# Optimization experiments

Measured on AMD Instinct MI355X. Metric: run time of the kernel, lower is better.

Reference implementation:

```python
import math
import jax
import jax.numpy as jnp
from jax import lax

D_MODEL = 1024
BATCH = 2
SEQ = 8192
DEPTH = 4
DEC_BATCH = 1
DEC_SEQ = 16384

N_AB_LAYERS = (DEPTH + 1) // 2
N_CD_LAYERS = DEPTH // 2
D_FF = 4 * D_MODEL
MIX_WIDTH = 3 * D_MODEL // 2
NORM_EPS = 1e-5

RWKV_HEAD = 64
RWKV_WIDTH = D_MODEL // 2
RWKV_HEADS = RWKV_WIDTH // RWKV_HEAD
DECAY_LORA = 64
ICLR_LORA = 64
GATE_LORA = 128
RWKV_GN_EPS = 64e-5
A_IN = 3 * RWKV_WIDTH + 2 * DECAY_LORA + 2 * ICLR_LORA + GATE_LORA

SSM_HEAD = 64
SSM_WIDTH = D_MODEL
SSM_HEADS = SSM_WIDTH // SSM_HEAD
SSM_GROUPS = 2
SSM_STATE = 128
SSM_CONV = 4
SSM_CHUNK = 128
SSM_CONV_DIM = SSM_WIDTH + 2 * SSM_GROUPS * SSM_STATE
B_IN = SSM_WIDTH + SSM_CONV_DIM + 2 * SSM_HEADS
AB_IN = A_IN + B_IN

HG_HEADS = 8
HG_KDIM = 128
HG_VDIM = 64
HG_FDIM = HG_HEADS * HG_KDIM
HG_WIDTH = HG_HEADS * HG_VDIM
HG_CHUNK = 16
C_IN = 3 * HG_FDIM + 2 * HG_WIDTH

RET_HEADS = 4
RET_KDIM = 128
RET_VDIM = 256
RET_QK = RET_HEADS * RET_KDIM
RET_WIDTH = RET_HEADS * RET_VDIM
RET_CHUNK = 128
ROPE_BASE = 10000.0
D_IN = 2 * RET_QK + 2 * RET_WIDTH
CD_IN = C_IN + D_IN


def rms_norm(x, g, eps=NORM_EPS):
    xf = x.astype(jnp.float32)
    y = xf * lax.rsqrt(jnp.mean(xf * xf, axis=-1, keepdims=True) + eps)
    return (y * g.astype(jnp.float32)).astype(x.dtype)


def head_rms_norm(x, w, eps):
    xf = x.astype(jnp.float32)
    y = xf * lax.rsqrt(jnp.mean(xf * xf, axis=-1, keepdims=True) + eps)
    y = y.reshape(*x.shape[:-2], -1)
    return (y * w.astype(jnp.float32)).astype(x.dtype)


def head_group_norm(x, w, b, eps):
    xf = x.astype(jnp.float32)
    xc = xf - jnp.mean(xf, axis=-1, keepdims=True)
    y = xc * lax.rsqrt(jnp.mean(xc * xc, axis=-1, keepdims=True) + eps)
    y = y.reshape(*x.shape[:-2], -1)
    return (y * w.astype(jnp.float32) + b.astype(jnp.float32)).astype(x.dtype)


def l2_normalize(x, eps=1e-12):
    xf = x.astype(jnp.float32)
    n = jnp.sqrt(jnp.sum(xf * xf, axis=-1, keepdims=True))
    return (xf / jnp.maximum(n, eps)).astype(x.dtype)


def split_heads(t, n_heads, head_dim):
    return t.reshape(*t.shape[:-1], n_heads, head_dim)


def both_dirs(fwd, bwd):
    return jnp.concatenate([fwd, jnp.flip(bwd, axis=1)], axis=0)


def split_dirs(t):
    return both_dirs(t[:, :, 0], t[:, :, 1])


def merge_dirs(y):
    n = y.shape[0] // 2
    return y[:n] + jnp.flip(y[n:], axis=1)


def shift_prev(x):
    return jnp.pad(x, ((0, 0), (1, 0), (0, 0)))[:, :-1]


def shift_next(x):
    return jnp.pad(x, ((0, 0), (0, 1), (0, 0)))[:, 1:]


def centred_depthwise_conv(x, w, b):
    width = w.shape[0]
    left = width // 2
    T = x.shape[1]
    xp = jnp.pad(x, ((0, 0), (left, width - 1 - left), (0, 0)))
    y = b
    for j in range(width):
        y = y + xp[:, j:j + T] * w[j]
    return y


def rotary(x):
    T, half = x.shape[1], x.shape[-1] // 2
    inv_freq = ROPE_BASE ** (-jnp.arange(half, dtype=jnp.float32) / half)
    ang = jnp.arange(T, dtype=jnp.float32)[:, None] * inv_freq[None, :]
    cos = jnp.cos(ang)[:, None, :]
    sin = jnp.sin(ang)[:, None, :]
    xf = x.astype(jnp.float32)
    x1, x2 = xf[..., :half], xf[..., half:]
    return jnp.concatenate([x1 * cos - x2 * sin, x2 * cos + x1 * sin], axis=-1).astype(x.dtype)


def hgrn_lower_bounds(lb_param):
    p = jax.nn.softmax(lb_param.astype(jnp.float32), axis=1)
    return jnp.cumsum(p, axis=1) - p[:, :1]


def rwkv7_scan(r, w, k, v, kk, a):
    n, _, h, dh = r.shape

    def step(S, inp):
        r_t, w_t, k_t, v_t, kk_t, a_t = (t.astype(jnp.float32) for t in inp)
        sa = jnp.einsum("nhij,nhj->nhi", S, -kk_t)
        S = (S * w_t[:, :, None, :] + sa[:, :, :, None] * (kk_t * a_t)[:, :, None, :]
             + v_t[:, :, :, None] * k_t[:, :, None, :])
        return S, jnp.einsum("nhij,nhj->nhi", S, r_t)

    xs = tuple(jnp.moveaxis(t, 1, 0) for t in (r, w, k, v, kk, a))
    _, o = lax.scan(step, jnp.zeros((n, h, dh, dh), jnp.float32), xs)
    return jnp.moveaxis(o, 0, 1)


def ssd_chunk_scan(x, da, bm, cm):
    n, T, H, P = x.shape
    G, S = bm.shape[2], bm.shape[3]
    E, L = H // G, SSM_CHUNK
    nc = T // L
    x = x.reshape(n, nc, L, G, E, P)
    bm = bm.reshape(n, nc, L, G, S)
    cm = cm.reshape(n, nc, L, G, S)
    a_cs = jnp.cumsum(da.astype(jnp.float32).reshape(n, nc, L, G, E).transpose(0, 1, 3, 4, 2), axis=-1)
    causal = jnp.tril(jnp.ones((L, L), dtype=bool))
    seg = jnp.where(causal, a_cs[..., :, None] - a_cs[..., None, :], -jnp.inf)
    cb = jnp.einsum("nclgs,ncmgs->ncglm", cm, bm)
    y_diag = jnp.einsum("ncgelm,ncmgep->nclgep", cb[:, :, :, None] * jnp.exp(seg), x)
    states = jnp.einsum("nclgs,ncgel,nclgep->ncgeps", bm, jnp.exp(a_cs[..., -1:] - a_cs), x)
    chunk_decay = jnp.exp(a_cs[..., -1])

    def step(h, inp):
        st, dec = inp
        return h * dec[..., None, None] + st.astype(jnp.float32), h

    _, h_prev = lax.scan(step, jnp.zeros((n, G, E, P, S), jnp.float32),
                         (jnp.moveaxis(states, 1, 0), jnp.moveaxis(chunk_decay, 1, 0)))
    y_off = jnp.einsum("nclgs,ncgeps,ncgel->nclgep", cm, jnp.moveaxis(h_prev, 0, 1), jnp.exp(a_cs))
    return (y_diag + y_off).reshape(n, T, H, P)


def gla_chunk_scan(q, k, v, log_f):
    n, T, H, K = q.shape
    V, L = v.shape[-1], HG_CHUNK
    nc = T // L
    q = q.astype(jnp.float32).reshape(n, nc, L, H, K)
    k = k.astype(jnp.float32).reshape(n, nc, L, H, K)
    v = v.reshape(n, nc, L, H, V)
    b = jnp.cumsum(log_f.astype(jnp.float32).reshape(n, nc, L, H, K), axis=2)
    b_ref = b[:, :, L // 2:L // 2 + 1]
    causal = jnp.tril(jnp.ones((L, L), dtype=bool))
    attn = jnp.einsum("nclhk,ncmhk->nchlm", q * jnp.exp(b - b_ref), k * jnp.exp(b_ref - b))
    o_intra = jnp.einsum("nchlm,ncmhv->nclhv", jnp.where(causal, attn, 0.0), v)

    def step(S, inp):
        qc, kc, vc, dec = inp
        o = jnp.einsum("nlhk,nhkv->nlhv", qc, S)
        S = S * dec[..., None] + jnp.einsum("nlhk,nlhv->nhkv", kc, vc.astype(jnp.float32))
        return S, o

    xs = (jnp.moveaxis(q * jnp.exp(b), 1, 0),
          jnp.moveaxis(k * jnp.exp(b[:, :, -1:] - b), 1, 0),
          jnp.moveaxis(v, 1, 0),
          jnp.moveaxis(jnp.exp(b[:, :, -1]), 1, 0))
    _, o_inter = lax.scan(step, jnp.zeros((n, H, K, V), jnp.float32), xs)
    return (o_intra + jnp.moveaxis(o_inter, 0, 1)).reshape(n, T, H, V)


def retention_chunk_scan(q, k, v, log_gamma):
    n, T, H, K = q.shape
    V, L = v.shape[-1], RET_CHUNK
    nc = T // L
    q = q.astype(jnp.float32).reshape(n, nc, L, H, K)
    k = k.astype(jnp.float32).reshape(n, nc, L, H, K)
    v = v.reshape(n, nc, L, H, V)
    pos = jnp.arange(L, dtype=jnp.float32)
    rel = pos[:, None] - pos[None, :]
    intra_decay = jnp.exp(jnp.where(rel >= 0, rel * log_gamma[:, :, None, None], -jnp.inf))
    scores = jnp.einsum("nclhk,ncmhk->nchlm", q, k) * intra_decay[:, None]
    o_intra = jnp.einsum("nchlm,ncmhv->nclhv", scores, v)
    q_dec = q * jnp.exp((pos[:, None] + 1.0) * log_gamma[:, None, :])[:, None, :, :, None]
    k_dec = k * jnp.exp((L - 1.0 - pos)[:, None] * log_gamma[:, None, :])[:, None, :, :, None]
    chunk_decay = jnp.exp(L * log_gamma)

    def step(S, inp):
        qc, kc, vc = inp
        o = jnp.einsum("nlhk,nhkv->nlhv", qc, S)
        S = S * chunk_decay[:, :, None, None] + jnp.einsum("nlhk,nlhv->nhkv", kc, vc.astype(jnp.float32))
        return S, o

    xs = (jnp.moveaxis(q_dec, 1, 0), jnp.moveaxis(k_dec, 1, 0), jnp.moveaxis(v, 1, 0))
    _, o_inter = lax.scan(step, jnp.zeros((n, H, K, V), jnp.float32), xs)
    return (o_intra + jnp.moveaxis(o_inter, 0, 1)).reshape(n, T, H, V)


def rwkv7_mixer(u, mu, w0, w2, a0, a2, g2, k_k, k_a, r_k, gn_w, gn_b):
    bsz, T, _ = u.shape
    W = RWKV_WIDTH
    u = u + mu[0] * (shift_prev(u) - u) + mu[1] * (shift_next(u) - u)
    o1 = 3 * W
    o2 = o1 + 2 * DECAY_LORA
    o3 = o2 + 2 * ICLR_LORA
    r, k, v = u[..., :W], u[..., W:2 * W], u[..., 2 * W:o1]
    w_lo = u[..., o1:o2].reshape(bsz, T, 2, DECAY_LORA)
    a_lo = u[..., o2:o3].reshape(bsz, T, 2, ICLR_LORA)
    g = jax.nn.sigmoid(u[..., o3:]) @ g2
    w_raw = (w0 + jnp.einsum("btdr,drc->btdc", jnp.tanh(w_lo), w2)).astype(jnp.float32)
    decay = jnp.exp(-jnp.exp(-jax.nn.softplus(-w_raw) - 0.5))
    a = jax.nn.sigmoid(a0 + jnp.einsum("btdr,drc->btdc", a_lo, a2))
    kk = l2_normalize(split_heads(k * k_k, RWKV_HEADS, RWKV_HEAD))
    k_dir = k[:, :, None, :] * (1.0 + (a - 1.0) * k_a)
    rh = split_heads(r, RWKV_HEADS, RWKV_HEAD)
    vh = split_heads(v, RWKV_HEADS, RWKV_HEAD)
    o = rwkv7_scan(both_dirs(rh, rh),
                   split_dirs(split_heads(decay, RWKV_HEADS, RWKV_HEAD)),
                   split_dirs(split_heads(k_dir, RWKV_HEADS, RWKV_HEAD)),
                   both_dirs(vh, vh), both_dirs(kk, kk),
                   split_dirs(split_heads(a, RWKV_HEADS, RWKV_HEAD)))
    o = head_group_norm(merge_dirs(o), gn_w, gn_b, RWKV_GN_EPS)
    bonus = jnp.sum(rh * split_heads(k, RWKV_HEADS, RWKV_HEAD) * split_heads(r_k, RWKV_HEADS, RWKV_HEAD),
                    axis=-1, keepdims=True) * vh
    return ((o + bonus.reshape(bsz, T, W).astype(o.dtype)) * g).astype(u.dtype)


# ... rest of the reference not shown
```

## Files before the change

### kernel.hip

```cpp
#include <hip/hip_runtime.h>
#include <hip/hip_cooperative_groups.h>
#include <cstdio>
#include <cstdint>
namespace cg = cooperative_groups;

#define LAS __attribute__((address_space(3)))
typedef _Float16 h16;
typedef _Float16 h16x8 __attribute__((ext_vector_type(8)));
typedef _Float16 h16x4 __attribute__((ext_vector_type(4)));
typedef float f32x4 __attribute__((ext_vector_type(4)));

constexpr int D = 1024, FF = 4096, MIXW = 1536, MG = 16384;
constexpr int A_IN = 1920, B_IN = 2592, AB_IN = 4512, C_IN = 4096, D_IN = 3072, CD_IN = 7168;
constexpr int LDA_ = 2048, LDB_ = 2816, LDC_ = 4096, LDD_ = 3072;
constexpr int CH_R = 128, CH_M = 256, CH_H = 128, CH_T = 256;
constexpr int SUB = 8;
constexpr int NWAVES = 8, NTHR = 512;
constexpr int LDS_BYTES = 147456;
constexpr size_t MiB = 1u << 20;
constexpr size_t WS_ROT = 0, WS_DEC = 8 * MiB, WS_W = 10 * MiB, WS_HN = 43 * MiB, WS_MIX = 75 * MiB, WS_U = 123 * MiB, WS_ST = 251 * MiB, WS_O = 315 * MiB, WS_BAR = 347 * MiB, WS_END = 348 * MiB;
constexpr size_t W_IN1 = WS_W, W_IN2 = WS_W + 8 * MiB, W_OUT = WS_W + 14 * MiB, W_F1 = WS_W + 17 * MiB, W_F2 = WS_W + 25 * MiB;

struct Args { const float* in[32]; float* out; unsigned char* ws; };
enum { I_XP = 0, I_XS, I_LNMIX, I_LNFFN, I_LNFINAL, I_WOUT, I_W1, I_W2, I_ABW, I_MU, I_W0, I_RW2, I_A0, I_A2, I_G2, I_KK, I_KA, I_RK, I_GNW, I_GNB,
// ... 616 lines not shown
                for (int nt = 0; nt < 4; ++nt) acc[mt][nt] = (f32x4){0.f, 0.f, 0.f, 0.f};
#pragma unroll 1
            for (int jb = 0; jb <= ib; ++jb) {
                __syncthreads();
                if (jb == 0) mamba_stage_bc(C, Cs, false, 256 + g * 128, b, dir, c * 256 + 64 * ib);
                mamba_stage_bc(C, Bs, false, g * 128, b, dir, c * 256 + 64 * jb);
                mamba_stage_xt<false>(C, Xt, As, g, b, dir, c * 256 + 64 * jb, 0);
                __syncthreads();
                if (jb == 0) {
#pragma unroll
                    for (int ks = 0; ks < 4; ++ks) { h16x8 hf[4];
#pragma unroll
                        for (int nt = 0; nt < 4; ++nt) hf[nt] = *(const h16x8*)(Hg + (size_t)(16 * nt + fr) * 128 + ks * 32 + fq * 8);
#pragma unroll
                        for (int mt = 0; mt < 4; ++mt) { const h16x8 a = *(const LAS h16x8*)(Cs + (16 * mt + fr) * 136 + ks * 32 + fq * 8);
#pragma unroll
                            for (int nt = 0; nt < 4; ++nt) acc[mt][nt] = __builtin_amdgcn_mfma_f32_16x16x32_f16(a, hf[nt], acc[mt][nt], 0, 0, 0); } }
#pragma unroll
                    for (int mt = 0; mt < 4; ++mt)
#pragma unroll
                        for (int jj = 0; jj < 4; ++jj) { const float rs = __expf(As[w * 256 + 64 * ib + 16 * mt + fq * 4 + jj]);
#pragma unroll
                            for (int nt = 0; nt < 4; ++nt) acc[mt][nt][jj] *= rs; }
                }
                {
                    const int gm = w >> 1, gn = w & 1;
                    f32x4 g0 = (f32x4){0.f, 0.f, 0.f, 0.f}, g1 = (f32x4){0.f, 0.f, 0.f, 0.f};
#pragma unroll
                    for (int ks = 0; ks < 4; ++ks) { const h16x8 a = *(const LAS h16x8*)(Cs + (16 * gm + fr) * 136 + ks * 32 + fq * 8);
                        const h16x8 k0 = *(const LAS h16x8*)(Bs + (32 * gn + fr) * 136 + ks * 32 + fq * 8), k1 = *(const LAS h16x8*)(Bs + (32 * gn + 16 + fr) * 136 + ks * 32 + fq * 8);
                        g0 = __builtin_amdgcn_mfma_f32_16x16x32_f16(a, k0, g0, 0, 0, 0); g1 = __builtin_amdgcn_mfma_f32_16x16x32_f16(a, k1, g1, 0, 0, 0); }
#pragma unroll
                    for (int jj = 0; jj < 4; ++jj) { const int l = 16 * gm + fq * 4 + jj; Gs[l * 72 + 32 * gn + fr] = (h16)g0[jj]; Gs[l * 72 + 32 * gn + 16 + fr] = (h16)g1[jj]; }
                }
                __syncthreads();
#pragma unroll
                for (int ks = 0; ks < 2; ++ks) {
                    h16x8 bx[4];
#pragma unroll
                    for (int nt = 0; nt < 4; ++nt) bx[nt] = *(const LAS h16x8*)(Xt + (64 * w + 16 * nt + fr) * 72 + ks * 32 + fq * 8);
                    const LAS float* Am = As + w * 256 + 64 * jb + ks * 32 + fq * 8;
                    const f32x4 am0 = *(const LAS f32x4*)Am, am1 = *(const LAS f32x4*)(Am + 4);
                    const float am[8] = {am0.x, am0.y, am0.z, am0.w, am1.x, am1.y, am1.z, am1.w};
                    const int Mb = 64 * jb + ks * 32 + fq * 8;
#pragma unroll
                    for (int mt = 0; mt < 4; ++mt) { const int l = 16 * mt + fr, Lg = 64 * ib + l; const float Al = As[w * 256 + Lg];
                        const h16x8 gr = *(const LAS h16x8*)(Gs + l * 72 + ks * 32 + fq * 8); h16x8 a;
#pragma unroll
                        for (int e = 0; e < 8; ++e) a[e] = (h16)((Mb + e <= Lg) ? (float)gr[e] * __expf(Al - am[e]) : 0.f);
#pragma unroll
                        for (int nt = 0; nt < 4; ++nt) acc[mt][nt] = __builtin_amdgcn_mfma_f32_16x16x32_f16(a, bx[nt], acc[mt][nt], 0, 0, 0); }
                }
            }
#pragma unroll
            for (int mt = 0; mt < 4; ++mt)
#pragma unroll
                for (int jj = 0; jj < 4; ++jj) { const int Lg = 64 * ib + 16 * mt + fq * 4 + jj; const int p = c * 256 + Lg, t = dir ? T - 1 - p : p; h16* op = outp + ((size_t)b * T + t) * ldo + hd * 64 + fr;
#pragma unroll
                    for (int nt = 0; nt < 4; ++nt) op[16 * nt] = (h16)acc[mt][nt][jj]; }
        }
    }
}

template <int MX, int PASS>
__device__ __forceinline__ void diag_scan(Ctx& C) {
    constexpr int CH = MXC<MX>::CH, NH = MXC<MX>::NH, LDU = MXC<MX>::LDU;
    const int lane = C.lane, T = C.T, NC = T / CH, j = C.j;
    const int nunits = C.nseq * 2 * NC * NH;
    const h16* U = (const h16*)(C.ws + WS_U);
    const h16* BC = (const h16*)(C.ws + WS_U + 88 * MiB); const float* DT = (const float*)(C.ws + WS_U + 104 * MiB);
    const float* ROT = (const float*)(C.ws + WS_ROT);
    float* DEC = (float*)(C.ws + WS_DEC);
    LAS float* wl = (LAS float*)(C.lds + C.wave * 12288);
    for (int unit = C.gw; unit < nunits; unit += C.ngw) {
        const int hd = unit % NH; int r = unit / NH; const int c = r % NC; r /= NC; const int dir = r & 1, b = r >> 1;
        const int slotid = ((b * 2 + dir) * NC + c) * NH + hd;
        float* slot = (float*)(C.ws + WS_ST) + (size_t)slotid * 8192;
        float S[128];
        if (PASS == 1) {
#pragma unroll
            for (int q = 0; q < 128; ++q) S[q] = 0.f;
        } else {
#pragma unroll
            for (int q = 0; q < 128; ++q) S[q] = slot[q * 64 + lane];
        }
        float k0 = 0.f, k1 = 0.f, k2 = 0.f, k3 = 0.f, k4c = 0.f, gam = 1.f, dprod = 1.f, D0 = 1.f, D1 = 1.f;
        h16* outp; int ldo, ocol;
        if (MX == MX_MAMBA) { const int cc = hd * 64 + lane; const float* cw = IN(I_CONVW) + (size_t)j * 4 * 1536; k0 = cw[cc]; k1 = cw[1536 + cc]; k2 = cw[2 * 1536 + cc]; k3 = cw[3 * 1536 + cc]; k4c = IN(I_CONVB)[j * 1536 + cc];
            ocol = hd * 64 + lane; if (dir == 0) { outp = (h16*)(C.ws + WS_MIX) + 512; ldo = MIXW; } else { outp = (h16*)(C.ws + WS_O); ldo = 1024; } }
        else if (MX == MX_HGRN) {
            if (j == 1) { const float* lb = IN(I_HGLB); const int f0 = hd * 128 + lane;
                k0 = sigm(lb[(dir * 2 + 1) * 1024 + f0] - lb[(dir * 2 + 0) * 1024 + f0]); k1 = sigm(lb[(dir * 2 + 1) * 1024 + f0 + 64] - lb[(dir * 2 + 0) * 1024 + f0 + 64]); }
            ocol = hd * 64 + lane; if (dir == 0) { outp = (h16*)(C.ws + WS_MIX); ldo = MIXW; } else { outp = (h16*)(C.ws + WS_O); ldo = 512; } }
        else { gam = ret_gamma(C, dir, hd >> 2);
            ocol = hd * 64 + lane; if (dir == 0) { outp = (h16*)(C.ws + WS_MIX) + 512; ldo = MIXW; } else { outp = (h16*)(C.ws + WS_O); ldo = 1024; } }
#pragma unroll 1
        for (int sub = 0; sub < CH / SUB; ++sub) {
#pragma unroll
            for (int s = 0; s < SUB; ++s) {
                const int p = c * CH + sub * SUB + s, t = dir ? T - 1 - p : p; const size_t tok = (size_t)b * T + t;
                const h16* ur = U + tok * LDU;
                LAS float* q = wl + s * 384;
                if (MX == MX_MAMBA) {
                    const int g = hd >> 3; const h16* bc = BC + tok * 512 + g * 128 + lane;
                    q[lane] = (float)bc[0]; q[64 + lane] = (float)bc[64];
                    if (PASS == 2) { q[128 + lane] = (float)bc[256]; q[192 + lane] = (float)bc[320]; }
                    const h16* xp = ur + 1024 + hd * 64 + lane;
                    float acc = k4c + k2 * (float)xp[0];
                    if (t >= 2) acc += k0 * (float)xp[-2 * LDU];
                    if (t >= 1) acc += k1 * (float)xp[-LDU];
                    if (t < T - 1) acc += k3 * (float)xp[LDU];
                    const float dt = DT[tok * 64 + dir * 16 + hd], dA = DT[tok * 64 + 32 + dir * 16 + hd];
                    q[256 + lane] = silu(acc) * dt; q[320] = dA; dprod *= dA;
                } else if (MX == MX_HGRN) {
                    const h16* fp = ur + 1024 + dir * 1024 + hd * 128 + lane;
                    const float f0 = k0 + (1.f - k0) * sigm((float)fp[0]), f1 = k1 + (1.f - k1) * sigm((float)fp[64]);
                    q[lane] = f0; q[64 + lane] = f1; D0 *= f0; D1 *= f1;
                    if (PASS == 2) { q[128 + lane] = (float)ur[hd * 128 + lane]; q[192 + lane] = (float)ur[hd * 128 + 64 + lane]; }
                    q[256 + lane] = (float)ur[3072 + hd * 64 + lane];
                } else {
                    const int h = hd >> 2; const float cs = ROT[t * 128 + lane], sn = ROT[t * 128 + 64 + lane];
                    const float x1 = (float)ur[512 + h * 128 + lane], x2 = (float)ur[512 + h * 128 + 64 + lane];
                    q[lane] = (x1 * cs - x2 * sn) * 0.08838834764831845f; q[64 + lane] = (x2 * cs + x1 * sn) * 0.08838834764831845f;
                    if (PASS == 2) { const float y1 = (float)ur[h * 128 + lane], y2 = (float)ur[h * 128 + 64 + lane]; q[128 + lane] = y1 * cs - y2 * sn; q[192 + lane] = y2 * cs + y1 * sn; }
                    q[256 + lane] = (float)ur[1024 + hd * 64 + lane];
                }
            }
            WAVE_SYNC();
#pragma unroll 1
            for (int s = 0; s < SUB; ++s) {
                const LAS f32x4* q = (const LAS f32x4*)(wl + s * 384);
                const float vv = wl[s * 384 + 256 + lane];
                const float dec = (MX == MX_MAMBA) ? wl[s * 384 + 320] : gam;
                float o0 = 0.f, o1 = 0.f, o2 = 0.f, o3 = 0.f;
#pragma unroll
                for (int k4 = 0; k4 < 32; ++k4) { const f32x4 a4 = q[k4];
                    if (MX == MX_HGRN) { S[4 * k4] = a4.x * (S[4 * k4] - vv) + vv; S[4 * k4 + 1] = a4.y * (S[4 * k4 + 1] - vv) + vv; S[4 * k4 + 2] = a4.z * (S[4 * k4 + 2] - vv) + vv; S[4 * k4 + 3] = a4.w * (S[4 * k4 + 3] - vv) + vv; }
                    else { S[4 * k4] = S[4 * k4] * dec + a4.x * vv; S[4 * k4 + 1] = S[4 * k4 + 1] * dec + a4.y * vv; S[4 * k4 + 2] = S[4 * k4 + 2] * dec + a4.z * vv; S[4 * k4 + 3] = S[4 * k4 + 3] * dec + a4.w * vv; }
                    if (PASS == 2) { const f32x4 q4 = q[32 + k4]; o0 += S[4 * k4] * q4.x; o1 += S[4 * k4 + 1] * q4.y; o2 += S[4 * k4 + 2] * q4.z; o3 += S[4 * k4 + 3] * q4.w; } }
                if (PASS == 2) { const int p = c * CH + sub * SUB + s, t = dir ? T - 1 - p : p; outp[((size_t)b * T + t) * ldo + ocol] = (h16)((o0 + o1) + (o2 + o3)); }
            }
            WAVE_SYNC();
        }
        if (PASS == 1) {
#pragma unroll
            for (int q = 0; q < 128; ++q) slot[q * 64 + lane] = S[q];
            if (MX == MX_MAMBA) { if (lane == 0) DEC[slotid] = dprod; }
            if (MX == MX_HGRN) { DEC[(size_t)slotid * 128 + lane] = D0; DEC[(size_t)slotid * 128 + 64 + lane] = D1; }
        }
    }
}
template <int MX>
__device__ __forceinline__ void diag_cross(Ctx& C) {
    constexpr int CH = MXC<MX>::CH, NH = MXC<MX>::NH;
    const int T = C.T, NC = T / CH, nchains = C.nseq * 2 * NH;
    const float* DEC = (const float*)(C.ws + WS_DEC);
    for (int idx = C.gtid; idx < nchains * 8192; idx += C.ngt) {
        const int chain = idx >> 13, e = idx & 8191, hd = chain % NH; int r = chain / NH; const int dir = r & 1, b = r >> 1;
        float gch = 1.f;
        if (MX == MX_RET) { const float lg = -__expf(IN(I_RETLD)[(C.j * 2 + dir) * 4 + (hd >> 2)]); gch = __expf(lg * (float)CH); }
        float carry = 0.f;
#pragma unroll 4
        for (int c = 0; c < NC; ++c) {
            const int slotid = ((b * 2 + dir) * NC + c) * NH + hd;
            float* p = (float*)(C.ws + WS_ST) + (size_t)slotid * 8192 + e;
            const float sl = *p; *p = carry;
            const float d = (MX == MX_HGRN) ? DEC[(size_t)slotid * 128 + (e >> 6)] : (MX == MX_MAMBA) ? DEC[slotid] : gch;
            carry = d * carry + sl;
        }
    }
}

constexpr int RQ_OFF = 0, RK_OFF = 17408, RV_OFF = 36864, RM_OFF = 73728;
__device__ __forceinline__ void ret_stage_qk(Ctx& C, LAS h16* dst, bool transposed, int colbase, float scale, float lg2, int wbase, int b, int dir, int p0) {
    const int T = C.T, m = C.tid >> 3, i0 = (C.tid & 7) * 8;
    const int p = p0 + m, t = dir ? T - 1 - p : p; const size_t tok = (size_t)b * T + t;
    const h16* U = (const h16*)(C.ws + WS_U); const float* ROT = (const float*)(C.ws + WS_ROT);
    const h16x8 x1 = *(const h16x8*)(U + tok * LDD_ + colbase + i0), x2 = *(const h16x8*)(U + tok * LDD_ + colbase + 64 + i0);
    const f32x4 c0 = *(const f32x4*)(ROT + t * 128 + i0), c1 = *(const f32x4*)(ROT + t * 128 + i0 + 4), s0 = *(const f32x4*)(ROT + t * 128 + 64 + i0), s1 = *(const f32x4*)(ROT + t * 128 + 64 + i0 + 4);
    const float cs[8] = {c0.x, c0.y, c0.z, c0.w, c1.x, c1.y, c1.z, c1.w}, sn[8] = {s0.x, s0.y, s0.z, s0.w, s1.x, s1.y, s1.z, s1.w};
    const float sc = transposed ? scale * exp2f((float)(wbase - m) * lg2) : scale;
    h16x8 y1, y2;
#pragma unroll
    for (int e = 0; e < 8; ++e) { const float a = (float)x1[e], bb = (float)x2[e]; y1[e] = (h16)((a * cs[e] - bb * sn[e]) * sc); y2[e] = (h16)((bb * cs[e] + a * sn[e]) * sc); }
    if (!transposed) { *(LAS h16x8*)(dst + m * 136 + i0) = y1; *(LAS h16x8*)(dst + m * 136 + 64 + i0) = y2; }
    else {
#pragma unroll
        for (int e = 0; e < 8; ++e) { dst[(i0 + e) * 72 + m] = y1[e]; dst[(64 + i0 + e) * 72 + m] = y2[e]; } }
}
__device__ __forceinline__ void ret_stage_vt(Ctx& C, LAS h16* Vt, int h, int b, int dir, int p0) {
    const int T = C.T; const h16* U = (const h16*)(C.ws + WS_U);
#pragma unroll
    for (int q = 0; q < 4; ++q) { const int it = C.tid + 512 * q, m = it >> 5, cb = it & 31;
        const int p = p0 + m, t = dir ? T - 1 - p : p; const size_t tok = (size_t)b * T + t;
        const h16x8 x = *(const h16x8*)(U + tok * LDD_ + 1024 + h * 256 + cb * 8);
#pragma unroll
        for (int e = 0; e < 8; ++e) Vt[(cb * 8 + e) * 72 + m] = x[e]; }
}
__device__ __forceinline__ void ret_mfma_pass1(Ctx& C) {
    const int T = C.T, NCH = T / 256, nunits = C.nseq * 2 * NCH * 4, lane = C.lane, w = C.wave, fr = lane & 15, fq = lane >> 4;
    LAS h16* Kt = (LAS h16*)(C.lds + RK_OFF); LAS h16* Vt = (LAS h16*)(C.lds + RV_OFF);
    for (int unit = blockIdx.x; unit < nunits; unit += gridDim.x) {
        const int h = unit & 3; int r = unit >> 2; const int c = r % NCH; r /= NCH; const int dir = r & 1, b = r >> 1;
        const float lg2 = -__expf(IN(I_RETLD)[(C.j * 2 + dir) * 4 + h]) * 1.4426950408889634f;
        f32x4 acc[8][2];
#pragma unroll
        for (int mt = 0; mt < 8; ++mt) { acc[mt][0] = (f32x4){0.f, 0.f, 0.f, 0.f}; acc[mt][1] = (f32x4){0.f, 0.f, 0.f, 0.f}; }
#pragma unroll 1
        for (int jb = 0; jb < 4; ++jb) {
            __syncthreads();
            ret_stage_qk(C, Kt, true, 512 + h * 128, 0.08838834764831845f, lg2, 255 - 64 * jb, b, dir, c * 256 + 64 * jb);
            ret_stage_vt(C, Vt, h, b, dir, c * 256 + 64 * jb);
            __syncthreads();
#pragma unroll
            for (int ks = 0; ks < 2; ++ks) {
                const h16x8 b0 = *(const LAS h16x8*)(Vt + (32 * w + fr) * 72 + ks * 32 + fq * 8), b1 = *(const LAS h16x8*)(Vt + (32 * w + 16 + fr) * 72 + ks * 32 + fq * 8);
#pragma unroll
                for (int mt = 0; mt < 8; ++mt) { const h16x8 a = *(const LAS h16x8*)(Kt + (16 * mt + fr) * 72 + ks * 32 + fq * 8);
                    acc[mt][0] = __builtin_amdgcn_mfma_f32_16x16x32_f16(a, b0, acc[mt][0], 0, 0, 0); acc[mt][1] = __builtin_amdgcn_mfma_f32_16x16x32_f16(a, b1, acc[mt][1], 0, 0, 0); }
            }
        }
        float* Sg = (float*)(C.ws + WS_ST) + (size_t)unit * 32768;
#pragma unroll
        for (int mt = 0; mt < 8; ++mt)
#pragma unroll
            for (int nt = 0; nt < 2; ++nt) *(f32x4*)(Sg + (size_t)(32 * w + 16 * nt + fr) * 128 + 16 * mt + fq * 4) = acc[mt][nt];
    }
}
__device__ __forceinline__ void ret_mfma_cross(Ctx& C) {
    const int T = C.T, NCH = T / 256, nchains = C.nseq * 2 * 4;
    for (int idx = C.gtid; idx < nchains * 32768; idx += C.ngt) {
        const int chain = idx >> 15, e = idx & 32767, h = chain & 3, dir = (chain >> 2) & 1, b = chain >> 3;
        const float gch = __expf(-__expf(IN(I_RETLD)[(C.j * 2 + dir) * 4 + h]) * 256.f);
        float carry = 0.f;
#pragma unroll 4
        for (int c = 0; c < NCH; ++c) { float* p = (float*)(C.ws + WS_ST) + (size_t)((((b * 2 + dir) * NCH + c) * 4) + h) * 32768 + e; const float sl = *p; *p = carry; carry = gch * carry + sl; }
    }
}
__device__ __forceinline__ void ret_mfma_pass2(Ctx& C) {
    const int T = C.T, NCH = T / 256, nunits = C.nseq * 2 * NCH * 4, lane = C.lane, w = C.wave, fr = lane & 15, fq = lane >> 4;
    LAS h16* Qs = (LAS h16*)(C.lds + RQ_OFF); LAS h16* Ks = (LAS h16*)(C.lds + RK_OFF); LAS h16* Vt = (LAS h16*)(C.lds + RV_OFF); LAS h16* Ms = (LAS h16*)(C.lds + RM_OFF);
    for (int unit = blockIdx.x; unit < nunits; unit += gridDim.x) {
        const int h = unit & 3; int r = unit >> 2; const int c = r % NCH; r /= NCH; const int dir = r & 1, b = r >> 1;
        const float lg2 = -__expf(IN(I_RETLD)[(C.j * 2 + dir) * 4 + h]) * 1.4426950408889634f;
        const float* Sg = (const float*)(C.ws + WS_ST) + (size_t)unit * 32768;
        h16x8 sf[2][4];
#pragma unroll
        for (int nt = 0; nt < 2; ++nt)
#pragma unroll
            for (int ks = 0; ks < 4; ++ks) { const float* p = Sg + (size_t)(32 * w + 16 * nt + fr) * 128 + ks * 32 + fq * 8; const f32x4 a = *(const f32x4*)p, bb = *(const f32x4*)(p + 4);
                sf[nt][ks][0] = (h16)a.x; sf[nt][ks][1] = (h16)a.y; sf[nt][ks][2] = (h16)a.z; sf[nt][ks][3] = (h16)a.w; sf[nt][ks][4] = (h16)bb.x; sf[nt][ks][5] = (h16)bb.y; sf[nt][ks][6] = (h16)bb.z; sf[nt][ks][7] = (h16)bb.w; }
        h16* outp; int ldo; if (dir == 0) { outp = (h16*)(C.ws + WS_MIX) + 512; ldo = MIXW; } else { outp = (h16*)(C.ws + WS_O); ldo = 1024; }
#pragma unroll 1
        for (int ib = 0; ib < 4; ++ib) {
            f32x4 acc[4][2];
#pragma unroll
            for (int mt = 0; mt < 4; ++mt) { acc[mt][0] = (f32x4){0.f, 0.f, 0.f, 0.f}; acc[mt][1] = (f32x4){0.f, 0.f, 0.f, 0.f}; }
#pragma unroll 1
            for (int jb = 0; jb <= ib; ++jb) {
                __syncthreads();
                if (jb == 0) ret_stage_qk(C, Qs, false, h * 128, 1.f, lg2, 0, b, dir, c * 256 + 64 * ib);
                ret_stage_qk(C, Ks, false, 512 + h * 128, 0.08838834764831845f, lg2, 0, b, dir, c * 256 + 64 * jb);
                ret_stage_vt(C, Vt, h, b, dir, c * 256 + 64 * jb);
                __syncthreads();
                {
                    const int gm = w >> 1, gn = w & 1;
                    f32x4 g0 = (f32x4){0.f, 0.f, 0.f, 0.f}, g1 = (f32x4){0.f, 0.f, 0.f, 0.f};
#pragma unroll
                    for (int ks = 0; ks < 4; ++ks) { const h16x8 a = *(const LAS h16x8*)(Qs + (16 * gm + fr) * 136 + ks * 32 + fq * 8);
                        const h16x8 k0 = *(const LAS h16x8*)(Ks + (32 * gn + fr) * 136 + ks * 32 + fq * 8), k1 = *(const LAS h16x8*)(Ks + (32 * gn + 16 + fr) * 136 + ks * 32 + fq * 8);
                        g0 = __builtin_amdgcn_mfma_f32_16x16x32_f16(a, k0, g0, 0, 0, 0); g1 = __builtin_amdgcn_mfma_f32_16x16x32_f16(a, k1, g1, 0, 0, 0); }
#pragma unroll
                    for (int jj = 0; jj < 4; ++jj) { const int l = 16 * gm + fq * 4 + jj, Lg = 64 * ib + l;
                        const int m0 = 32 * gn + fr, M0 = 64 * jb + m0, M1 = M0 + 16;
                        Ms[l * 72 + m0] = (h16)((M0 <= Lg) ? g0[jj] * exp2f((float)(Lg - M0) * lg2) : 0.f);
                        Ms[l * 72 + m0 + 16] = (h16)((M1 <= Lg) ? g1[jj] * exp2f((float)(Lg - M1) * lg2) : 0.f); }
                }
                __syncthreads();
#pragma unroll
                for (int ks = 0; ks < 2; ++ks) {
                    const h16x8 b0 = *(const LAS h16x8*)(Vt + (32 * w + fr) * 72 + ks * 32 + fq * 8), b1 = *(const LAS h16x8*)(Vt + (32 * w + 16 + fr) * 72 + ks * 32 + fq * 8);
#pragma unroll
                    for (int mt = 0; mt < 4; ++mt) { const h16x8 a = *(const LAS h16x8*)(Ms + (16 * mt + fr) * 72 + ks * 32 + fq * 8);
                        acc[mt][0] = __builtin_amdgcn_mfma_f32_16x16x32_f16(a, b0, acc[mt][0], 0, 0, 0); acc[mt][1] = __builtin_amdgcn_mfma_f32_16x16x32_f16(a, b1, acc[mt][1], 0, 0, 0); }
                }
            }
            f32x4 ac2[4][2];
#pragma unroll
            for (int mt = 0; mt < 4; ++mt) { ac2[mt][0] = (f32x4){0.f, 0.f, 0.f, 0.f}; ac2[mt][1] = (f32x4){0.f, 0.f, 0.f, 0.f}; }
#pragma unroll
            for (int ks = 0; ks < 4; ++ks)
#pragma unroll
                for (int mt = 0; mt < 4; ++mt) { const h16x8 a = *(const LAS h16x8*)(Qs + (16 * mt + fr) * 136 + ks * 32 + fq * 8);
                    ac2[mt][0] = __builtin_amdgcn_mfma_f32_16x16x32_f16(a, sf[0][ks], ac2[mt][0], 0, 0, 0); ac2[mt][1] = __builtin_amdgcn_mfma_f32_16x16x32_f16(a, sf[1][ks], ac2[mt][1], 0, 0, 0); }
#pragma unroll
            for (int mt = 0; mt < 4; ++mt)
#pragma unroll
                for (int jj = 0; jj < 4; ++jj) { const int Lg = 64 * ib + 16 * mt + fq * 4 + jj; const float rs = exp2f((float)(Lg + 1) * lg2);
                    const int p = c * 256 + Lg, t = dir ? T - 1 - p : p; h16* op = outp + ((size_t)b * T + t) * ldo + h * 256 + 32 * w + fr;
                    op[0] = (h16)(acc[mt][0][jj] + ac2[mt][0][jj] * rs); op[16] = (h16)(acc[mt][1][jj] + ac2[mt][1][jj] * rs); }
        }
    }
}
__device__ __forceinline__ void mamba_final(Ctx& C) {
    const int lane = C.lane, j = C.j, c0 = lane * 16;
    const h16* U = (const h16*)(C.ws + WS_U); h16* MIX = (h16*)(C.ws + WS_MIX); const h16* O = (const h16*)(C.ws + WS_O); const h16* XS = (const h16*)(C.ws + WS_ST + 32 * MiB);
    const float dsk = IN(I_SSMD)[j * 16 + (lane >> 2)];
    for (int tok = C.gw; tok < MG; tok += C.ngw) {
        float y[16]; float ss = 0.f;
#pragma unroll
        for (int hf = 0; hf < 2; ++hf) {
            const int c = c0 + hf * 8;
            const h16x8 xs = *(const h16x8*)(XS + (size_t)tok * 1024 + c), yf = *(const h16x8*)(MIX + (size_t)tok * MIXW + 512 + c), yb = *(const h16x8*)(O + (size_t)tok * 1024 + c), z = *(const h16x8*)(U + (size_t)tok * LDB_ + c);
#pragma unroll
            for (int e = 0; e < 8; ++e) { const float v = ((float)yf[e] + (float)yb[e] + (float)xs[e] * dsk) * silu((float)z[e]); y[hf * 8 + e] = v; ss += v * v; }
        }
#pragma unroll
        for (int o = 1; o < 32; o <<= 1) ss += __shfl_xor(ss, o);
        const float rstd = rsqrtf(ss * (1.f / 512.f) + 1e-5f);
#pragma unroll
        for (int hf = 0; hf < 2; ++hf) { h16x8 w;
#pragma unroll
            for (int e = 0; e < 8; ++e) w[e] = (h16)(y[hf * 8 + e] * rstd * IN(I_SSMNW)[j * 1024 + c0 + hf * 8 + e]);
            *(h16x8*)(MIX + (size_t)tok * MIXW + 512 + c0 + hf * 8) = w; }
    }
}
__device__ __forceinline__ void hgrn_final(Ctx& C) {
    const int lane = C.lane, j = C.j, c0 = lane * 8;
    const h16* U = (const h16*)(C.ws + WS_U); h16* MIX = (h16*)(C.ws + WS_MIX); const h16* O = (const h16*)(C.ws + WS_O);
    for (int tok = C.gw; tok < MG; tok += C.ngw) {
        const h16x8 of = *(const h16x8*)(MIX + (size_t)tok * MIXW + c0), ob = *(const h16x8*)(O + (size_t)tok * 512 + c0), gg = *(const h16x8*)(U + (size_t)tok * LDC_ + 3584 + c0);
        float o[8], ss = 0.f;
#pragma unroll
        for (int e = 0; e < 8; ++e) { o[e] = (float)of[e] + (float)ob[e]; ss += o[e] * o[e]; }
        ss += __shfl_xor(ss, 1); ss += __shfl_xor(ss, 2); ss += __shfl_xor(ss, 4);
        const float rstd = rsqrtf(ss * (1.f / 64.f) + 1e-5f);
        h16x8 w;
#pragma unroll
        for (int e = 0; e < 8; ++e) w[e] = (h16)(o[e] * rstd * IN(I_HGNW)[j * 512 + c0 + e] * sigm((float)gg[e]));
        *(h16x8*)(MIX + (size_t)tok * MIXW + c0) = w;
    }
}
__device__ __forceinline__ void ret_final(Ctx& C) {
    const int lane = C.lane, j = C.j, c0 = lane * 16;
    const h16* U = (const h16*)(C.ws + WS_U); h16* MIX = (h16*)(C.ws + WS_MIX); const h16* O = (const h16*)(C.ws + WS_O);
    for (int tok = C.gw; tok < MG; tok += C.ngw) {
        float o[16], s = 0.f;
#pragma unroll
        for (int hf = 0; hf < 2; ++hf) { const h16x8 of = *(const h16x8*)(MIX + (size_t)tok * MIXW + 512 + c0 + hf * 8), ob = *(const h16x8*)(O + (size_t)tok * 1024 + c0 + hf * 8);
#pragma unroll
            for (int e = 0; e < 8; ++e) { o[hf * 8 + e] = (float)of[e] + (float)ob[e]; s += o[hf * 8 + e]; } }
#pragma unroll
        for (int q = 1; q < 16; q <<= 1) s += __shfl_xor(s, q);
        const float mean = s * (1.f / 256.f); float v2 = 0.f;
#pragma unroll
        for (int e = 0; e < 16; ++e) { o[e] -= mean; v2 += o[e] * o[e]; }
#pragma unroll
        for (int q = 1; q < 16; q <<= 1) v2 += __shfl_xor(v2, q);
        const float rstd = rsqrtf(v2 * (1.f / 256.f) + 1e-5f);
#pragma unroll
        for (int hf = 0; hf < 2; ++hf) { const h16x8 gg = *(const h16x8*)(U + (size_t)tok * LDD_ + 2048 + c0 + hf * 8); h16x8 w;
#pragma unroll
            for (int e = 0; e < 8; ++e) { const int cc = c0 + hf * 8 + e; w[e] = (h16)((o[hf * 8 + e] * rstd * IN(I_RETGW)[j * 1024 + cc] + IN(I_RETGB)[j * 1024 + cc]) * silu((float)gg[e])); }
            *(h16x8*)(MIX + (size_t)tok * MIXW + 512 + c0 + hf * 8) = w; }
    }
}

template <class Epi> __device__ __forceinline__ void run_gemm(Ctx& C, const h16* A, const h16* Bt, int N, int K, const Epi& E) {
    pg8::Gemm g{A, Bt, MG, N, K}; pg8::StaticOrder S; S.init(MG, N, (int)gridDim.x, (int)blockIdx.x);
    pg8::gemm_phase<Epi, pg8::StaticOrder>(C.lds, g, S, E, C.tid);
}

__global__ void __launch_bounds__(NTHR, 2) mega(Args args) {
    extern __shared__ __attribute__((aligned(16))) unsigned char lds_raw[];
    cg::grid_group grid = cg::this_grid();
    Ctx C;
#pragma unroll
    for (int i = 0; i < 32; ++i) C.in[i] = args.in[i];
    C.lds = (LAS unsigned char*)lds_raw; C.tid = threadIdx.x; C.lane = C.tid & 63; C.wave = __builtin_amdgcn_readfirstlane(C.tid >> 6);
    C.gw = blockIdx.x * NWAVES + C.wave; C.ngw = gridDim.x * NWAVES; C.gtid = blockIdx.x * NTHR + C.tid; C.ngt = gridDim.x * NTHR; C.ws = args.ws;
    h16* HN = (h16*)(C.ws + WS_HN); h16* MIX = (h16*)(C.ws + WS_MIX); h16* U = (h16*)(C.ws + WS_U);
    volatile LAS unsigned* bst = (volatile LAS unsigned*)(C.lds + LDS_BYTES - 16);
    if (threadIdx.x < 4) bst[threadIdx.x] = 0u;
    __syncthreads();
    const XcdBarrier xbar = xcd_barrier_post((unsigned*)(C.ws + WS_BAR), bst);
#define SYNC() xcd_barrier(xbar)
#ifndef PH
#define PH 0xFFFF
#endif
#ifndef DUP
#define DUP 0
#endif
#define P_(b, ...) do { for (int rep_ = 0; rep_ < 1 + ((DUP >> (b)) & 1); ++rep_) if (PH & (1 << (b))) { int t_ = threadIdx.x; asm volatile("" : "+v"(t_)); C.tid = t_; C.lane = t_ & 63; C.wave = __builtin_amdgcn_readfirstlane(t_ >> 6); C.gw = blockIdx.x * NWAVES + C.wave; C.gtid = blockIdx.x * NTHR + t_; __VA_ARGS__; } } while (0)
#pragma unroll 1
    for (int layer = 0; layer < 4; ++layer) {
        C.layer = layer; C.j = layer >> 1;
        P_(0, phase_weights(C)); if (layer == 0) grid.sync(); else SYNC();
#pragma unroll 1
        for (int grp = 0; grp < 2; ++grp) {
            C.grp = grp; C.nseq = grp == 0 ? 2 : 1; C.T = grp == 0 ? 8192 : 16384;
            C.hdst = args.out + (size_t)grp * MG * D; C.hsrc = (layer == 0) ? args.in[grp == 0 ? I_XP : I_XS] : C.hdst;
            P_(1, phase_norm(C, C.hsrc, IN(I_LNMIX) + layer * D, HN)); SYNC();
            if ((layer & 1) == 0) {
                P_(2, run_gemm(C, HN, (const h16*)(C.ws + W_IN1), LDA_, D, pg8::EpiF16<0>{U, LDA_})); SYNC();
                P_(3, rwkv_pre(C)); SYNC();
                P_(4, rwkv_scan<1>(C)); SYNC();
                P_(5, rwkv_cross(C)); SYNC();
                P_(6, rwkv_scan<2>(C)); SYNC();
                P_(7, rwkv_final(C)); SYNC();
                P_(2, run_gemm(C, HN, (const h16*)(C.ws + W_IN2), LDB_, D, pg8::EpiF16<0>{U, LDB_})); SYNC();
                P_(8, mamba_pre(C)); SYNC();
                P_(9, mamba_mfma_pass1(C)); SYNC();
                P_(5, mamba_mfma_cross(C)); SYNC();
                P_(9, mamba_mfma_pass2(C)); SYNC();
                P_(10, mamba_final(C)); SYNC();
            } else {
                P_(2, run_gemm(C, HN, (const h16*)(C.ws + W_IN1), LDC_, D, pg8::EpiF16<0>{U, LDC_})); SYNC();
                P_(11, diag_scan<MX_HGRN, 1>(C)); SYNC();
                P_(5, diag_cross<MX_HGRN>(C)); SYNC();
                P_(11, diag_scan<MX_HGRN, 2>(C)); SYNC();
                P_(12, hgrn_final(C)); SYNC();
                P_(2, run_gemm(C, HN, (const h16*)(C.ws + W_IN2), LDD_, D, pg8::EpiF16<0>{U, LDD_})); SYNC();
                P_(13, ret_mfma_pass1(C)); SYNC();
                P_(5, ret_mfma_cross(C)); SYNC();
                P_(13, ret_mfma_pass2(C)); SYNC();
                P_(14, ret_final(C)); SYNC();
            }
            P_(15, run_gemm(C, MIX, (const h16*)(C.ws + W_OUT), D, MIXW, pg8::EpiRes{C.hsrc, C.hdst, D})); SYNC();
            P_(1, phase_norm(C, C.hdst, IN(I_LNFFN) + layer * D, HN)); SYNC();
            P_(2, run_gemm(C, HN, (const h16*)(C.ws + W_F1), FF, D, pg8::EpiF16<1>{U, FF})); SYNC();
            P_(15, run_gemm(C, U, (const h16*)(C.ws + W_F2), D, FF, pg8::EpiRes{C.hdst, C.hdst, D})); SYNC();
        }
    }
    P_(1, phase_final_norm(C, args.out, IN(I_LNFINAL)));
}

extern "C" void kernel_launch(void* const* d_in, const int* in_sizes, int n_in, void* d_out, int out_size, void* d_ws, size_t ws_size, hipStream_t stream) {
    static int grid = 0;
    if (grid == 0) {
        if (n_in != 32 || ws_size < WS_END) { fprintf(stderr, "kernel_launch: unexpected n_in %d or ws_size %zu (< %zu)\n", n_in, ws_size, (size_t)WS_END); grid = -1; return; }
        int dev = 0, cus = 0, per_cu = 0;
        hipGetDevice(&dev); hipDeviceGetAttribute(&cus, hipDeviceAttributeMultiprocessorCount, dev);
        if (hipFuncSetAttribute((const void*)mega, hipFuncAttributeMaxDynamicSharedMemorySize, LDS_BYTES) != hipSuccess) { fprintf(stderr, "kernel_launch: hipFuncSetAttribute failed\n"); grid = -1; return; }
        if (hipOccupancyMaxActiveBlocksPerMultiprocessor(&per_cu, (const void*)mega, NTHR, LDS_BYTES) != hipSuccess || per_cu < 1) { fprintf(stderr, "kernel_launch: occupancy query says %d\n", per_cu); per_cu = 1; }
        (void)hipGetLastError();
        grid = cus * per_cu;
    }
    if (grid < 0) return;
    if (hipMemsetAsync((char*)d_ws + WS_BAR, 0, XCD_BAR_WORDS * 4, stream) != hipSuccess) { fprintf(stderr, "kernel_launch: memset failed\n"); return; }
    Args a{};
    for (int i = 0; i < 32; ++i) a.in[i] = (const float*)d_in[i];
    a.out = (float*)d_out; a.ws = (unsigned char*)d_ws;
    void* params[] = {&a};
    hipError_t e = hipLaunchCooperativeKernel((const void*)mega, dim3(grid), dim3(NTHR), params, LDS_BYTES, stream);
    if (e != hipSuccess) fprintf(stderr, "kernel_launch: cooperative launch failed: %s (grid %d)\n", hipGetErrorString(e), grid);
}
```

Baseline: 14.90 ms.

## Replace HGRN2 diagonal scan with chunked bf16 MFMA formulation

```diff
diff --git a/kernel.hip b/kernel.hip
--- a/kernel.hip
+++ b/kernel.hip
@@ -942,6 +942,134 @@
         }
     }
 }
+
+typedef short s16x4 __attribute__((ext_vector_type(4)));
+typedef __bf16 b16x8 __attribute__((ext_vector_type(8)));
+typedef unsigned u32x2 __attribute__((ext_vector_type(2)));
+typedef float f32x2_t __attribute__((ext_vector_type(2)));
+typedef __bf16 bf16x2_t __attribute__((ext_vector_type(2)));
+__device__ __forceinline__ unsigned cvt_pk_bf16(float lo, float hi) { const f32x2_t v = {lo, hi}; const bf16x2_t b = __builtin_convertvector(v, bf16x2_t); return __builtin_bit_cast(unsigned, b); }
+__device__ __forceinline__ s16x4 cvt4_bf16(f32x4 v) { const unsigned a = cvt_pk_bf16(v.x, v.y), b = cvt_pk_bf16(v.z, v.w); s16x4 r; r[0] = (short)(a & 0xffff); r[1] = (short)(a >> 16); r[2] = (short)(b & 0xffff); r[3] = (short)(b >> 16); return r; }
+constexpr int HQ_OFF = 0, HK_OFF = 4352, HT_OFF = 8704, HV_OFF = 13824, HE8_OFF = 16384, HE15_OFF = 16896, HWAVE_LDS = 18432;
+template <int PASS>
+__device__ __forceinline__ void hgrn_mfma(Ctx& C) {
+    const int lane = C.lane, T = C.T, NC = T / CH_H, j = C.j, fr = lane & 15, fq = lane >> 4;
+    const int nunits = C.nseq * 2 * NC * 8;
+    const h16* U = (const h16*)(C.ws + WS_U);
+    float* DEC = (float*)(C.ws + WS_DEC);
+    LAS unsigned char* wl = C.lds + C.wave * HWAVE_LDS;
+    LAS unsigned short* QB = (LAS unsigned short*)(wl + HQ_OFF); LAS unsigned short* KB = (LAS unsigned short*)(wl + HK_OFF);
+    LAS unsigned short* KT = (LAS unsigned short*)(wl + HT_OFF); LAS unsigned short* VT = (LAS unsigned short*)(wl + HV_OFF);
+    LAS float* E8 = (LAS float*)(wl + HE8_OFF); LAS float* E15 = (LAS float*)(wl + HE15_OFF);
+    for (int unit = C.gw; unit < nunits; unit += C.ngw) {
+        const int hd = unit & 7; int r_ = unit >> 3; const int c = r_ % NC; r_ /= NC; const int dir = r_ & 1, b = r_ >> 1;
+        float* Sg = (float*)(C.ws + WS_ST) + (size_t)unit * 8192;
+        float lb0 = 0.f, lb1 = 0.f;
+        if (j == 1) { const float* lbp = IN(I_HGLB); const int f0 = hd * 128 + lane;
+            lb0 = sigm(lbp[(dir * 2 + 1) * 1024 + f0] - lbp[(dir * 2 + 0) * 1024 + f0]); lb1 = sigm(lbp[(dir * 2 + 1) * 1024 + f0 + 64] - lbp[(dir * 2 + 0) * 1024 + f0 + 64]); }
+        f32x4 S[8][4];
+#pragma unroll
+        for (int mt = 0; mt < 8; ++mt)
+#pragma unroll
+            for (int nt = 0; nt < 4; ++nt) S[mt][nt] = (PASS == 1) ? (f32x4){0.f, 0.f, 0.f, 0.f} : *(const f32x4*)(Sg + (size_t)(16 * nt + fr) * 128 + 16 * mt + 4 * fq);
+        float dlog0 = 0.f, dlog1 = 0.f;
+        h16* outp; int ldo; if (dir == 0) { outp = (h16*)(C.ws + WS_MIX); ldo = MIXW; } else { outp = (h16*)(C.ws + WS_O); ldo = 512; }
+#pragma unroll 1
+        for (int sb = 0; sb < CH_H / 16; ++sb) {
+            const int p0 = c * CH_H + sb * 16;
+            {
+                unsigned pk[8];
+#pragma unroll
+                for (int r = 0; r < 16; r += 2) { const int pa = p0 + r, ta = dir ? T - 1 - pa : pa, tb = dir ? ta - 1 : ta + 1;
+                    const float va = (float)U[((size_t)b * T + ta) * LDC_ + 3072 + hd * 64 + lane], vb = (float)U[((size_t)b * T + tb) * LDC_ + 3072 + hd * 64 + lane];
+                    pk[r >> 1] = cvt_pk_bf16(va, vb); }
+#pragma unroll
+                for (int q = 0; q < 4; ++q) *(LAS u32x2*)(VT + lane * 20 + 4 * q) = (u32x2){pk[2 * q], pk[2 * q + 1]};
+            }
+#pragma unroll 1
+            for (int ch = 0; ch < 2; ++ch) {
+                const int k = lane + 64 * ch; const float lb = ch ? lb1 : lb0;
+                float bb[16], kv[16]; float run = 0.f;
+#pragma unroll
+                for (int r = 0; r < 16; ++r) { const int pp = p0 + r, t = dir ? T - 1 - pp : pp;
+                    const float x = (float)U[((size_t)b * T + t) * LDC_ + 1024 + dir * 1024 + hd * 128 + k];
+                    const float om = (1.f - lb) / (1.f + __expf(x));
+                    const float ff = lb + (1.f - lb) / (1.f + __expf(-x));
+                    kv[r] = om; run += __logf(ff); bb[r] = run; }
+                const float b8 = bb[8], b15 = bb[15];
+                unsigned pk[8];
+#pragma unroll
+                for (int r = 0; r < 16; r += 2) {
+                    const float ka = kv[r] * __expf(b8 - bb[r]), kb2 = kv[r + 1] * __expf(b8 - bb[r + 1]);
+                    const unsigned pkk = cvt_pk_bf16(ka, kb2); pk[r >> 1] = pkk;
+                    if (PASS == 2) {
+                        const int pa = p0 + r, ta = dir ? T - 1 - pa : pa, tb = dir ? ta - 1 : ta + 1;
+                        const float qa = (float)U[((size_t)b * T + ta) * LDC_ + hd * 128 + k] * __expf(bb[r] - b8), qb = (float)U[((size_t)b * T + tb) * LDC_ + hd * 128 + k] * __expf(bb[r + 1] - b8);
+                        const unsigned pkq = cvt_pk_bf16(qa, qb);
+                        QB[r * 136 + k] = (unsigned short)(pkq & 0xffff); QB[(r + 1) * 136 + k] = (unsigned short)(pkq >> 16);
+                        KB[r * 136 + k] = (unsigned short)(pkk & 0xffff); KB[(r + 1) * 136 + k] = (unsigned short)(pkk >> 16);
+                    }
+                }
+#pragma unroll
+                for (int q = 0; q < 4; ++q) *(LAS u32x2*)(KT + k * 20 + 4 * q) = (u32x2){pk[2 * q], pk[2 * q + 1]};
+                E8[k] = __expf(b8); E15[k] = __expf(b15 - b8);
+                if (ch == 0) dlog0 += b15; else dlog1 += b15;
+            }
+            WAVE_SYNC();
+#pragma unroll
+            for (int mt = 0; mt < 8; ++mt) { const f32x4 e4 = *(const LAS f32x4*)(E8 + 16 * mt + 4 * fq);
+#pragma unroll
+                for (int nt = 0; nt < 4; ++nt) S[mt][nt] = S[mt][nt] * e4; }
+            s16x4 vt[4];
+#pragma unroll
+            for (int nt = 0; nt < 4; ++nt) vt[nt] = *(const LAS s16x4*)(VT + (16 * nt + fr) * 20 + 4 * fq);
+            if (PASS == 2) {
+                f32x4 oT[4];
+#pragma unroll
+                for (int nt = 0; nt < 4; ++nt) oT[nt] = (f32x4){0.f, 0.f, 0.f, 0.f};
+#pragma unroll
+                for (int mt = 0; mt < 8; ++mt) { const s16x4 qf = *(const LAS s16x4*)(QB + fr * 136 + 16 * mt + 4 * fq);
+#pragma unroll
+                    for (int nt = 0; nt < 4; ++nt) oT[nt] = __builtin_amdgcn_mfma_f32_16x16x16bf16_1k(cvt4_bf16(S[mt][nt]), qf, oT[nt], 0, 0, 0); }
+                f32x4 sT = (f32x4){0.f, 0.f, 0.f, 0.f};
+#pragma unroll
+                for (int ks = 0; ks < 4; ++ks) { const b16x8 ka = *(const LAS b16x8*)(KB + fr * 136 + 32 * ks + 8 * fq), qb = *(const LAS b16x8*)(QB + fr * 136 + 32 * ks + 8 * fq);
+                    sT = __builtin_amdgcn_mfma_f32_16x16x32_bf16(ka, qb, sT, 0, 0, 0); }
+#pragma unroll
+                for (int jj = 0; jj < 4; ++jj) if (4 * fq + jj > fr) sT[jj] = 0.f;
+                const s16x4 sb4 = cvt4_bf16(sT);
+#pragma unroll
+                for (int nt = 0; nt < 4; ++nt) oT[nt] = __builtin_amdgcn_mfma_f32_16x16x16bf16_1k(vt[nt], sb4, oT[nt], 0, 0, 0);
+                const int pp = p0 + fr, t = dir ? T - 1 - pp : pp; h16* op = outp + ((size_t)b * T + t) * ldo + hd * 64 + 4 * fq;
+#pragma unroll
+                for (int nt = 0; nt < 4; ++nt) { h16x4 w; w[0] = (h16)oT[nt][0]; w[1] = (h16)oT[nt][1]; w[2] = (h16)oT[nt][2]; w[3] = (h16)oT[nt][3]; *(h16x4*)(op + 16 * nt) = w; }
+            }
+#pragma unroll
+            for (int mt = 0; mt < 8; ++mt) { const s16x4 kf = *(const LAS s16x4*)(KT + (16 * mt + fr) * 20 + 4 * fq); const f32x4 e4 = *(const LAS f32x4*)(E15 + 16 * mt + 4 * fq);
+#pragma unroll
+                for (int nt = 0; nt < 4; ++nt) { S[mt][nt] = __builtin_amdgcn_mfma_f32_16x16x16bf16_1k(kf, vt[nt], S[mt][nt], 0, 0, 0); S[mt][nt] = S[mt][nt] * e4; } }
+            WAVE_SYNC();
+        }
+        if (PASS == 1) {
+#pragma unroll
+            for (int mt = 0; mt < 8; ++mt)
+#pragma unroll
+                for (int nt = 0; nt < 4; ++nt) *(f32x4*)(Sg + (size_t)(16 * nt + fr) * 128 + 16 * mt + 4 * fq) = S[mt][nt];
+            DEC[(size_t)unit * 128 + lane] = __expf(dlog0); DEC[(size_t)unit * 128 + 64 + lane] = __expf(dlog1);
+        }
+    }
+}
+__device__ __forceinline__ void hgrn_cross(Ctx& C) {
+    const int T = C.T, NC = T / CH_H, nchains = C.nseq * 2 * 8;
+    const float* DEC = (const float*)(C.ws + WS_DEC);
+    for (int idx = C.gtid; idx < nchains * 8192; idx += C.ngt) {
+        const int chain = idx >> 13, e = idx & 8191, hd = chain & 7, dir = (chain >> 3) & 1, b = chain >> 4;
+        float carry = 0.f;
+#pragma unroll 4
+        for (int c = 0; c < NC; ++c) { const int slotid = ((b * 2 + dir) * NC + c) * 8 + hd; float* p = (float*)(C.ws + WS_ST) + (size_t)slotid * 8192 + e;
+            const float sl = *p; *p = carry; carry = DEC[(size_t)slotid * 128 + (e & 127)] * carry + sl; }
+    }
+}
 __device__ __forceinline__ void mamba_final(Ctx& C) {
     const int lane = C.lane, j = C.j, c0 = lane * 16;
     const h16* U = (const h16*)(C.ws + WS_U); h16* MIX = (h16*)(C.ws + WS_MIX); const h16* O = (const h16*)(C.ws + WS_O); const h16* XS = (const h16*)(C.ws + WS_ST + 32 * MiB);
@@ -1056,9 +1184,9 @@
                 P_(10, mamba_final(C)); SYNC();
             } else {
                 P_(2, run_gemm(C, HN, (const h16*)(C.ws + W_IN1), LDC_, D, pg8::EpiF16<0>{U, LDC_})); SYNC();
-                P_(11, diag_scan<MX_HGRN, 1>(C)); SYNC();
-                P_(5, diag_cross<MX_HGRN>(C)); SYNC();
-                P_(11, diag_scan<MX_HGRN, 2>(C)); SYNC();
+                P_(11, hgrn_mfma<1>(C)); SYNC();
+                P_(5, hgrn_cross(C)); SYNC();
+                P_(11, hgrn_mfma<2>(C)); SYNC();
                 P_(12, hgrn_final(C)); SYNC();
                 P_(2, run_gemm(C, HN, (const h16*)(C.ws + W_IN2), LDD_, D, pg8::EpiF16<0>{U, LDD_})); SYNC();
                 P_(13, ret_mfma_pass1(C)); SYNC();
```

Result: faster. 13.71 ms (-8.0%).
